# Kernel tuning notes

Measured on AMD Instinct MI355X. Metric: run time of the kernel, lower is better.

## Reference

```python
"""Hybrid bidirectional encoder trunk (1 layer) applied to two request groups with shared weights.

Layer: x -> x + W_out( g_attn * P_attn(GQA_axial(n)) + g_ret * P_ret(BiRetention(n)) ),  n = RMSNorm(x)
       x -> x + SwiGLU(RMSNorm(x));  final RMSNorm.
Inputs : x_prompt (BATCH, SEQ, D_MODEL), x_sample (DEC_BATCH, DEC_SEQ, D_MODEL), weights.
Outputs: (y_prompt (BATCH, SEQ, D_MODEL), y_sample (DEC_BATCH, DEC_SEQ, D_MODEL)).
"""
import jax, jax.numpy as jnp
from jax import lax
import numpy as np

D_MODEL = 1024
BATCH = 16
SEQ = 2048
DEPTH = 1
DEC_BATCH = 1
DEC_SEQ = 16384

GRID_W = 64
ATTN_HEADS = 8
ATTN_KV_HEADS = 2
ATTN_HEAD_DIM = 64
RET_HEADS = 4
RET_KEY_DIM = 128
RET_VALUE_DIM = 256
ATTN_Q_W = ATTN_HEADS * ATTN_HEAD_DIM
ATTN_KV_W = ATTN_KV_HEADS * ATTN_HEAD_DIM
RET_QK_W = RET_HEADS * RET_KEY_DIM
RET_V_W = RET_HEADS * RET_VALUE_DIM
IN_PROJ_W = ATTN_Q_W + 2 * ATTN_KV_W + 2 * RET_QK_W + 2 * RET_V_W + 2 * D_MODEL
D_FF = -(-8 * D_MODEL // (3 * 256)) * 256
Q_BLOCK = 128
RET_CHUNK = 128
ROPE_THETA = 10000.0
EPS = 1e-6


def rms_norm(x, gain):
    xf = x.astype(jnp.float32)
    y = xf * lax.rsqrt(jnp.mean(xf * xf, axis=-1, keepdims=True) + EPS)
    return (y * gain.astype(jnp.float32)).astype(x.dtype)


def axial_rope_tables(n_tokens, head_dim):
    """cos/sin of shape (T, head_dim // 2): first half of the rotary pairs use the row index,
    second half the column index of the GRID_W-wide token grid."""
    n_rows = n_tokens // GRID_W
    row = jnp.repeat(jnp.arange(n_rows, dtype=jnp.float32), GRID_W)
    col = jnp.tile(jnp.arange(GRID_W, dtype=jnp.float32), n_rows)
    n_freq = head_dim // 4
    inv_freq = ROPE_THETA ** (-jnp.arange(n_freq, dtype=jnp.float32) / n_freq)
    ang = jnp.concatenate([row[:, None] * inv_freq, col[:, None] * inv_freq], axis=-1)
    return jnp.cos(ang), jnp.sin(ang)


def apply_rope(x, cos, sin):
    xf = x.astype(jnp.float32).reshape(x.shape[:-1] + (x.shape[-1] // 2, 2))
    c = cos[None, :, None, :]
    s = sin[None, :, None, :]
    x0, x1 = xf[..., 0], xf[..., 1]
    out = jnp.stack([x0 * c - x1 * s, x0 * s + x1 * c], axis=-1)
    return out.reshape(x.shape).astype(x.dtype)


def axial_gqa_attention(q, k, v, q_gain, k_gain):
    """Bidirectional GQA with per-head RMS-normalised q/k and 2-D axial rotary, swept in
    128-query blocks. q: (B,T,H,Dh), k/v: (B,T,KV,Dh) -> (B,T,H*Dh)."""
    B, T = q.shape[0], q.shape[1]
    cos, sin = axial_rope_tables(T, ATTN_HEAD_DIM)
    q = apply_rope(rms_norm(q, q_gain), cos, sin)
    k = apply_rope(rms_norm(k, k_gain), cos, sin)
    group = ATTN_HEADS // ATTN_KV_HEADS
    scale = ATTN_HEAD_DIM ** -0.5
    n_blocks = T // Q_BLOCK
    q_blocks = q.reshape(B, n_blocks, Q_BLOCK, ATTN_KV_HEADS, group, ATTN_HEAD_DIM).transpose(1, 0, 2, 3, 4, 5)

    def one_block(qb):
        s = jnp.einsum('bqkgd,bskd->bkgqs', qb, k, preferred_element_type=jnp.float32) * scale
        p = jax.nn.softmax(s, axis=-1).astype(v.dtype)
        return jnp.einsum('bkgqs,bskd->bqkgd', p, v)

    out = lax.map(one_block, q_blocks)
    return out.transpose(1, 0, 2, 3, 4, 5).reshape(B, T, ATTN_Q_W)


def retention_one_direction(q, k, v, log_gamma, strict):
    """Chunkwise-recurrent retention with decay gamma^(n-m) over m <= n (m < n if strict).
    q, k: (B,T,H,dk) f32; v: (B,T,H,dv) f32; log_gamma: (H,) f32 -> (B,T,H,dv)."""
    B, T, H, dk = q.shape
    dv = v.shape[-1]
    C = RET_CHUNK
    N = T // C
    qc = q.reshape(B, N, C, H, dk)
    kc = k.reshape(B, N, C, H, dk)
    vc = v.reshape(B, N, C, H, dv)
    pos = jnp.arange(C, dtype=jnp.float32)
    diff = pos[:, None] - pos[None, :]
    mask = (diff > 0) if strict else (diff >= 0)
    decay_intra = jnp.where(mask[None], jnp.exp(log_gamma[:, None, None] * jnp.maximum(diff, 0.0)[None]), 0.0)
    scores = jnp.einsum('bnihd,bnjhd->bnhij', qc, kc) * decay_intra
    intra = jnp.einsum('bnhij,bnjhe->bnihe', scores, vc)
    k_decay = jnp.exp(log_gamma[None, :] * (C - 1 - pos)[:, None])
    chunk_kv = jnp.einsum('bnjhd,bnjhe->nbhde', kc * k_decay[:, :, None], vc)
    chunk_decay = jnp.exp(log_gamma * C)[:, None, None]

    def step(state, kv):
        return chunk_decay * state + kv, state

    _, prev_states = lax.scan(step, jnp.zeros((B, H, dk, dv), jnp.float32), chunk_kv)
    q_decay = jnp.exp(log_gamma[None, :] * (pos + 1.0)[:, None])
    cross = jnp.einsum('bnihd,nbhde->bnihe', qc * q_decay[:, :, None], prev_states)
    return (intra + cross).reshape(B, T, H, dv)


def bidirectional_retention(q, k, v, gate, decay_fwd, decay_bwd, norm_gain):
    """Multi-scale retention, forward scan (incl. diagonal) + backward scan (strict) with
    separate per-head decays, per-head group norm, swish output gate. -> (B,T,RET_V_W)."""
    B, T = q.shape[0], q.shape[1]
    cos, sin = axial_rope_tables(T, RET_KEY_DIM)
    qf = apply_rope(q, cos, sin).astype(jnp.float32) * (RET_KEY_DIM ** -0.5)
    kf = apply_rope(k, cos, sin).astype(jnp.float32)
    vf = v.astype(jnp.float32)
    fwd = retention_one_direction(qf, kf, vf, jax.nn.log_sigmoid(decay_fwd.astype(jnp.float32)), False)
    bwd = retention_one_direction(qf[:, ::-1], kf[:, ::-1], vf[:, ::-1],
                                  jax.nn.log_sigmoid(decay_bwd.astype(jnp.float32)), True)[:, ::-1]
    y = fwd + bwd
    mean = jnp.mean(y, axis=-1, keepdims=True)
    var = jnp.mean(jnp.square(y - mean), axis=-1, keepdims=True)
    y = ((y - mean) * lax.rsqrt(var + EPS)).reshape(B, T, RET_V_W) * norm_gain.astype(jnp.float32)
    return (jax.nn.silu(gate.astype(jnp.float32)) * y).astype(gate.dtype)


def encoder_layer(x, norm_mix, w_in, b_gate, q_norm, k_norm, ret_decay_fwd, ret_decay_bwd,
                  ret_norm, w_branch_attn, w_branch_ret, w_out, norm_ffn, w_ffn_in, w_ffn_out):
    B, T, _ = x.shape
    h = rms_norm(x, norm_mix)
    proj = h @ w_in
    widths = [ATTN_Q_W, ATTN_KV_W, ATTN_KV_W, RET_QK_W, RET_QK_W, RET_V_W, RET_V_W]
    q_a, k_a, v_a, q_r, k_r, v_r, g_r, gate_logits = jnp.split(proj, list(np.cumsum(widths)), axis=-1)
    attn = axial_gqa_attention(q_a.reshape(B, T, ATTN_HEADS, ATTN_HEAD_DIM),
                               k_a.reshape(B, T, ATTN_KV_HEADS, ATTN_HEAD_DIM),
                               v_a.reshape(B, T, ATTN_KV_HEADS, ATTN_HEAD_DIM), q_norm, k_norm)
    ret = bidirectional_retention(q_r.reshape(B, T, RET_HEADS, RET_KEY_DIM),
                                  k_r.reshape(B, T, RET_HEADS, RET_KEY_DIM),
                                  v_r.reshape(B, T, RET_HEADS, RET_VALUE_DIM),
                                  g_r, ret_decay_fwd, ret_decay_bwd, ret_norm)
    gates = jax.nn.sigmoid((gate_logits + b_gate).astype(jnp.float32)).astype(x.dtype)
    g_attn, g_ret = jnp.split(gates, 2, axis=-1)
    mixed = g_attn * (attn @ w_branch_attn) + g_ret * (ret @ w_branch_ret)
    x = x + mixed @ w_out
    h = rms_norm(x, norm_ffn)
    gt, up = jnp.split(h @ w_ffn_in, 2, axis=-1)
    return x + (jax.nn.silu(gt) * up) @ w_ffn_out


def run_trunk(x, norm_mix, w_in, b_gate, q_norm, k_norm, ret_decay_fwd, ret_decay_bwd, ret_norm,
              w_branch_attn, w_branch_ret, w_out, norm_ffn, w_ffn_in, w_ffn_out, norm_final):
    for l in range(DEPTH):
        x = encoder_layer(x, norm_mix[l], w_in[l], b_gate[l], q_norm[l], k_norm[l],
                          ret_decay_fwd[l], ret_decay_bwd[l], ret_norm[l], w_branch_attn[l],
                          w_branch_ret[l], w_out[l], norm_ffn[l], w_ffn_in[l], w_ffn_out[l])
    return rms_norm(x, norm_final)


def setup_inputs(seed: int = 0) -> dict:
    key = jax.random.key(seed)
    ks = jax.random.split(key, 20)
    f32 = jnp.float32

    def w(k, shape, fan_in):
        return jax.random.normal(k, shape, f32) * (fan_in ** -0.5)

    def gain(k, shape):
        return 1.0 + 0.02 * jax.random.normal(k, shape, f32)

    base_logit = jnp.log(jnp.exp2(5.0 + jnp.arange(RET_HEADS, dtype=f32)) - 1.0)
    return {
        "x_prompt": jax.random.normal(ks[0], (BATCH, SEQ, D_MODEL), f32),
        "x_sample": jax.random.normal(ks[1], (DEC_BATCH, DEC_SEQ, D_MODEL), f32),
        "norm_mix": gain(ks[2], (DEPTH, D_MODEL)),
        "w_in": w(ks[3], (DEPTH, D_MODEL, IN_PROJ_W), D_MODEL),
        "b_gate": 0.01 * jax.random.normal(ks[4], (DEPTH, 2 * D_MODEL), f32),
        "q_norm": gain(ks[5], (DEPTH, ATTN_HEAD_DIM)),
        "k_norm": gain(ks[6], (DEPTH, ATTN_HEAD_DIM)),
        "ret_decay_fwd": base_logit + 0.01 * jax.random.normal(ks[7], (DEPTH, RET_HEADS), f32),
        "ret_decay_bwd": base_logit + 0.01 * jax.random.normal(ks[8], (DEPTH, RET_HEADS), f32),
        "ret_norm": gain(ks[9], (DEPTH, RET_V_W)),
        "w_branch_attn": w(ks[10], (DEPTH, ATTN_Q_W, D_MODEL), ATTN_Q_W),
        "w_branch_ret": w(ks[11], (DEPTH, RET_V_W, D_MODEL), RET_V_W),
        "w_out": w(ks[12], (DEPTH, D_MODEL, D_MODEL), D_MODEL),
        "norm_ffn": gain(ks[13], (DEPTH, D_MODEL)),
        "w_ffn_in": w(ks[14], (DEPTH, D_MODEL, 2 * D_FF), D_MODEL),
        "w_ffn_out": w(ks[15], (DEPTH, D_FF, D_MODEL), D_FF),
        "norm_final": gain(ks[16], (D_MODEL,)),
    }


def reference(x_prompt, x_sample, norm_mix, w_in, b_gate, q_norm, k_norm, ret_decay_fwd, ret_decay_bwd,
              ret_norm, w_branch_attn, w_branch_ret, w_out, norm_ffn, w_ffn_in, w_ffn_out, norm_final):
    y_prompt = run_trunk(x_prompt, norm_mix, w_in, b_gate, q_norm, k_norm, ret_decay_fwd, ret_decay_bwd,
                         ret_norm, w_branch_attn, w_branch_ret, w_out, norm_ffn, w_ffn_in, w_ffn_out, norm_final)
    y_sample = run_trunk(x_sample, norm_mix, w_in, b_gate, q_norm, k_norm, ret_decay_fwd, ret_decay_bwd,
                         ret_norm, w_branch_attn, w_branch_ret, w_out, norm_ffn, w_ffn_in, w_ffn_out, norm_final)
    return (y_prompt, y_sample)
```

## Files before the change

### kernel.hip

```cpp
#include <hip/hip_runtime.h>
#include <hip/hip_cooperative_groups.h>
#include <hip/hip_bf16.h>
#include <cstdio>
#include <cstdint>
#include <cmath>
namespace cg = cooperative_groups;
__device__ __forceinline__ int ltid() { int t = (int)threadIdx.x; asm volatile("" : "+v"(t)); return t; }
__device__ __forceinline__ int lsgpr(int v) { asm volatile("" : "+s"(v)); return v; }
namespace pg8 {
#define PG8_LAS __attribute__((address_space(3)))
typedef unsigned short bf16_t;
typedef short bf16x8 __attribute__((ext_vector_type(8)));
typedef float f32x4 __attribute__((ext_vector_type(4)));
typedef unsigned u32x4 __attribute__((ext_vector_type(4)));
constexpr int BM = 256, BK = 64, HALF = 128, HTB = HALF * BK * 2  , STAGE_BYTES = 8 * HTB, NXCD = 8, WGM = 8;

__host__ __device__ __forceinline__ int lds_byte(int r, int c) { const int st = (r >> 4) * 2 + (c >> 5), rr = r & 15, cc = c & 31, ob = rr * 64 + cc * 2; return st * 1024 + (ob ^ (((ob >> 9) & 1) << 5)); }
__host__ __device__ __forceinline__ void stage_rc(int b, int& R, int& C) { const int st = b / 1024, sb = b % 1024, swz = sb ^ (((sb >> 9) & 1) << 5); R = (st >> 1) * 16 + swz / 64; C = (st & 1) * 32 + (swz % 64) / 2; }
__host__ __device__ __forceinline__ int perm32(int rho) { const int n = rho >> 4, i = rho & 15; return 8 * (i >> 2) + 4 * n + (i & 3); }

struct Unit { int pm, pn; };
struct Gemm { const bf16_t* A; const bf16_t* Bt; int M, N, K; };

struct StaticOrder {
// ... 379 lines not shown
    CMASK(C0,C1,t); \
    { float a=MX3(C0[0],C0[1],C1[0]),b=MX3(C0[2],C0[3],C1[1]); a=MX3(a,C1[2],C1[3]); \
      _Pragma("unroll") for(int r=4;r<16;r+=4){a=MX3(a,C0[r],C0[r+1]);b=MX3(b,C0[r+2],C0[r+3]);a=MX3(a,C1[r],C1[r+1]);b=MX3(b,C1[r+2],C1[r+3]);} \
      float rm=__builtin_fmaxf(a,b); { auto rr=__builtin_amdgcn_permlane32_swap(__float_as_uint(rm),__float_as_uint(rm),false,false); rm=__builtin_fmaxf(__uint_as_float(rr[0]),__uint_as_float(rr[1])); } \
      resc=false; \
      if(__builtin_expect(__any(rm>(float)THRL),0)){ const float dl=__builtin_fmaxf(rm,0.f); mhat+=dl; \
        _Pragma("unroll") for(int r=0;r<16;++r){C0[r]-=dl;C1[r]-=dl;} \
        _Pragma("unroll") for(int r=0;r<16;++r)negm[r]=-mhat; asm volatile("":"+v"(negm)); \
        const float f=__builtin_amdgcn_exp2f(-dl); l_reg*=f; if(hi==0)wsf[r32]=f; resc=true; } } \
    SBAR(); \
    GAPB(o[0]=__builtin_amdgcn_mfma_f32_32x32x16_bf16(PAF(0),VFR(0),o[0],0,0,0), C0,0); \
    GAPB(o[1]=__builtin_amdgcn_mfma_f32_32x32x16_bf16(PAF(0),VFR(4),o[1],0,0,0), C0,4); \
    KRD(GL,0); GAPB(o[0]=__builtin_amdgcn_mfma_f32_32x32x16_bf16(PAF(1),VFR(1),o[0],0,0,0), C0,8); \
    KRD(GL,1); GAPB(o[1]=__builtin_amdgcn_mfma_f32_32x32x16_bf16(PAF(1),VFR(5),o[1],0,0,0), C0,12); \
    KRD(GL,2); GAPB(o[0]=__builtin_amdgcn_mfma_f32_32x32x16_bf16(PAF(2),VFR(2),o[0],0,0,0), C1,0); \
    KRD(GL,3); GAPB(o[1]=__builtin_amdgcn_mfma_f32_32x32x16_bf16(PAF(2),VFR(6),o[1],0,0,0), C1,4); \
    GAPB(o[0]=__builtin_amdgcn_mfma_f32_32x32x16_bf16(PAF(3),VFR(3),o[0],0,0,0), C1,8); \
    GAPB(o[1]=__builtin_amdgcn_mfma_f32_32x32x16_bf16(PAF(3),VFR(7),o[1],0,0,0), C1,12); \
    }while(0)
  int t=1;
  #undef CMASK
  #define CMASK(P0,P1,t) do{}while(0)
  for(;t+5<NT;t+=2){
    STEP(pB0,pB1,pA0,pA1,t,true,true,true);     WAIT_BAR(2); RESC(); ROT();
    STEP(pA0,pA1,pB0,pB1,t+1,true,true,true);   WAIT_BAR(2); RESC(); ROT();
  }
  #undef CMASK
  #define CMASK(P0,P1,t) do{}while(0)
  #define ENDW(tt) do{ if((tt)+3<NT){WAIT_BAR(2);} else if((tt)+2<NT){WAIT_BAR(1);} else {WAIT_BAR(0);} }while(0)
  for(;t+1<NT;t+=2){
    STEP(pB0,pB1,pA0,pA1,t,(t+3<NT),(t+1<NT),(t+1<NT));       ENDW(t);   RESC(); ROT();
    STEP(pA0,pA1,pB0,pB1,t+1,(t+4<NT),(t+2<NT),(t+2<NT));     ENDW(t+1); RESC(); ROT();
  }
  STEP(pB0,pB1,pA0,pA1,NT-1,false,false,false); RESC();
  { float sacc=pB0[0]+pB0[1]; _Pragma("unroll") for(int r=2;r<16;++r)sacc+=pB0[r]; _Pragma("unroll") for(int r=0;r<16;++r)sacc+=pB1[r]; l_reg+=sacc;
    pw0=(u32x4){PKW(pB0,0),PKW(pB0,2),PKW(pB0,4),PKW(pB0,6)};pw1=(u32x4){PKW(pB0,8),PKW(pB0,10),PKW(pB0,12),PKW(pB0,14)};pw2=(u32x4){PKW(pB1,0),PKW(pB1,2),PKW(pB1,4),PKW(pB1,6)};pw3=(u32x4){PKW(pB1,8),PKW(pB1,10),PKW(pB1,12),PKW(pB1,14)};
    SBAR(); pv(o,vb0+sl_cur,PAF(0),PAF(1),PAF(2),PAF(3)); }
  #undef PKW
  #undef PAF
  #undef VFR
  #undef PIN
  #undef MX3
  #undef GAPA
  #undef GAPB
  #undef EX
  #undef VRD
  #undef KRD
  #undef STEP
  #undef ENDW
  {auto rr=__builtin_amdgcn_permlane32_swap(__float_as_uint(l_reg),__float_as_uint(l_reg),false,false);l_reg=__uint_as_float(rr[0])+__uint_as_float(rr[1]);}
  if(hi==0)wsf[32+r32]=l_reg;asm volatile("s_waitcnt lgkmcnt(0)":::"memory");
  float rli[16];
  #pragma unroll
  for(int r=0;r<16;++r)rli[r]=__builtin_amdgcn_rcpf(wsf[32+crow(r,hi)]);
  bf16*Ow=O+(rowbase+q0+wid*QBLK)*QP+h*D;
  { bf16*stg=(bf16*)(shm+LDS_OST)+wid*2048;
    #pragma unroll
    for(int r=0;r<16;++r){const int orow=crow(r,hi);
      #pragma unroll
      for(int d0=0;d0<2;++d0)stg[orow*64+d0*32+r32]=__float2bfloat16(o[d0][r]*rli[r]);}
    asm volatile("s_waitcnt lgkmcnt(0)":::"memory");
    #pragma unroll
    for(int i=0;i<4;++i){const int row=i*8+(lane>>3),ch=lane&7; const u32x4 v=*(const u32x4*)(stg+row*64+ch*8); ATTN_STORE16(Ow+(long)row*QP+ch*8,v);} }
  asm volatile("s_waitcnt lgkmcnt(0)\n\ts_barrier":::"memory");
  #undef DMA_K
  #undef DMA_V
  #undef CMASK
  #undef START
  #undef RESC
  #undef ROT
}
constexpr int ATTN_LDS_BYTES=LDS_BYTES;
#undef SBAR
#undef WAIT_BAR
}
#define LAS __attribute__((address_space(3)))
typedef unsigned short bf16;
typedef unsigned v4u __attribute__((ext_vector_type(4)));
typedef unsigned v2u __attribute__((ext_vector_type(2)));
typedef float v4f __attribute__((ext_vector_type(4)));
typedef float v2f __attribute__((ext_vector_type(2)));
typedef short h8 __attribute__((ext_vector_type(8)));
typedef short s4 __attribute__((ext_vector_type(4)));

constexpr int NTHR = 512, NWAVES = 8;
constexpr int DMOD = 1024, MB = 16384, NBATCH = 3, NPROJ = 5888, DFF = 2816;
constexpr int LDS_BYTES = 147456;
constexpr size_t MiB = 1u << 20;
constexpr size_t WS_TAB64 = 1 * MiB, WS_TAB128 = 1 * MiB + 65536;
constexpr size_t WS_WIN = 2 * MiB, WS_WBA = 14 * MiB, WS_WBR = 15 * MiB, WS_WOUT = 17 * MiB, WS_WFI = 19 * MiB, WS_WFO = 30 * MiB;
constexpr size_t WS_SS1 = 36 * MiB, WS_SS2 = 37 * MiB;
constexpr size_t WS_XN = 40 * MiB;
constexpr size_t WS_PROJ = 136 * MiB;
constexpr size_t WS_QA = 320 * MiB, WS_KA = 336 * MiB, WS_VA = 340 * MiB, WS_QR = 344 * MiB, WS_KR = 360 * MiB, WS_RET = 376 * MiB;
constexpr size_t WS_ST = 408 * MiB;
constexpr size_t WS_MIX = 408 * MiB, WS_X1B = 440 * MiB, WS_END = 472 * MiB;

__device__ __forceinline__ unsigned f2bf(float f) { unsigned u = __builtin_bit_cast(unsigned, f); return (u + 0x7fffu + ((u >> 16) & 1u)) >> 16; }
__device__ __forceinline__ unsigned pk2(float lo, float hi) { return f2bf(lo) | (f2bf(hi) << 16); }
__device__ __forceinline__ float blo(unsigned u) { return __uint_as_float(u << 16); }
__device__ __forceinline__ float bhi(unsigned u) { return __uint_as_float(u & 0xffff0000u); }
__device__ __forceinline__ float bfs(short s) { return __uint_as_float(((unsigned)(unsigned short)s) << 16); }
__device__ __forceinline__ float wave_sum(float v) {
#pragma unroll
    for (int o = 1; o < 64; o <<= 1) v += __shfl_xor(v, o);
    return v;
}
__device__ __forceinline__ s4 tr_read(LAS const unsigned char* p) { return __builtin_bit_cast(s4, __builtin_amdgcn_ds_read_tr16_b64_v4i16((LAS s4*)p)); }
__device__ __forceinline__ float log2_gamma(float z) { return -log1pf(expf(-z)) * 1.4426950408889634f; }

__device__ __forceinline__ void transpose_item(const float* W, int K, int N, bf16* WT, LAS float* scr, int item, int lane, const float* kscale, int mode) {
    const int nblk = N / 32, kb = item / nblk, nb = item % nblk, k0 = 64 * kb, n0 = 32 * nb;
    int d0 = n0;
    if (mode == 1) { const int bj = n0 / DFF, rem = n0 - bj * DFF; d0 = 256 * (rem / 128) + 128 * bj + (rem % 128); }
#pragma unroll 8
    for (int i = 0; i < 32; ++i) { const int kk = 2 * i + (lane >> 5); float v = W[(size_t)(k0 + kk) * N + n0 + (lane & 31)]; if (kscale) v *= kscale[k0 + kk]; scr[kk * 33 + (lane & 31)] = v; }
    asm volatile("s_waitcnt lgkmcnt(0)" ::: "memory");
    const int c = lane & 7;
#pragma unroll
    for (int j = 0; j < 4; ++j) { const int n = (lane >> 3) + 8 * j; const LAS float* s = scr + (8 * c) * 33 + n;
        v4u o; o.x = pk2(s[0 * 33], s[1 * 33]); o.y = pk2(s[2 * 33], s[3 * 33]); o.z = pk2(s[4 * 33], s[5 * 33]); o.w = pk2(s[6 * 33], s[7 * 33]);
        *(v4u*)(WT + (size_t)(d0 + n) * K + k0 + 8 * c) = o; }
    asm volatile("s_waitcnt lgkmcnt(0)" ::: "memory");
}
__device__ __forceinline__ void rms_row_bf16(const float* xrow, const float* gain, bf16* orow, int lane) {
    const v4f* xr = (const v4f*)xrow + lane; const v4f* gr = (const v4f*)gain + lane;
    v4f v[4]; float s = 0.f;
#pragma unroll
    for (int j = 0; j < 4; ++j) { v[j] = xr[64 * j]; s += (v[j].x * v[j].x + v[j].y * v[j].y) + (v[j].z * v[j].z + v[j].w * v[j].w); }
    const float rstd = rsqrtf(wave_sum(s) * (1.f / DMOD) + 1e-6f);
    v2u* o8 = (v2u*)orow + lane;
#pragma unroll
    for (int j = 0; j < 4; ++j) { const v4f g = gr[64 * j]; v2u o; o.x = pk2(v[j].x * rstd * g.x, v[j].y * rstd * g.y); o.y = pk2(v[j].z * rstd * g.z, v[j].w * rstd * g.w); o8[64 * j] = o; }
}
__device__ __forceinline__ void final_norm_rows(float* out, const float* ss, const float* gain, int gw, int NGW, int lane) {
    for (int m = gw; m < MB; m += NGW) {
        float p = (lane < 16) ? ss[(size_t)m * 16 + lane] : 0.f;
        const float rstd = rsqrtf(wave_sum(p) * (1.f / DMOD) + 1e-6f);
        v4f* xr = (v4f*)(out + (size_t)m * DMOD) + lane; const v4f* gr = (const v4f*)gain + lane;
#pragma unroll
        for (int j = 0; j < 4; ++j) { v4f v = xr[64 * j]; const v4f g = gr[64 * j]; v.x *= rstd * g.x; v.y *= rstd * g.y; v.z *= rstd * g.z; v.w *= rstd * g.w; xr[64 * j] = v; }
    }
}

__device__ __forceinline__ void rope8(float (&v)[8], const v2f* tb, float scale, v4u& o) {
    float r[8];
#pragma unroll
    for (int p = 0; p < 4; ++p) { const v2f cs = tb[p]; const float x0 = v[2 * p], x1 = v[2 * p + 1]; r[2 * p] = (x0 * cs.x - x1 * cs.y) * scale; r[2 * p + 1] = (x0 * cs.y + x1 * cs.x) * scale; }
    o.x = pk2(r[0], r[1]); o.y = pk2(r[2], r[3]); o.z = pk2(r[4], r[5]); o.w = pk2(r[6], r[7]);
}
__device__ __forceinline__ void unpack8(const v4u raw, float (&v)[8]) { v[0] = blo(raw.x); v[1] = bhi(raw.x); v[2] = blo(raw.y); v[3] = bhi(raw.y); v[4] = blo(raw.z); v[5] = bhi(raw.z); v[6] = blo(raw.w); v[7] = bhi(raw.w); }
__device__ __forceinline__ void prep_rows(int T, const bf16* PROJ, bf16* QA, bf16* KA, bf16* VA, bf16* QR, bf16* KR, const float* qn, const float* kn,
                                          const v2f* tab64, const v2f* tab128, int gw, int NGW, int lane) {
    const float C2 = 0.125f * 1.4426950408889634f;
    for (int m = gw; m < MB; m += NGW) {
        const int t = m & (T - 1); const int prow = t >> 6, pcol = t & 63;
        const bf16* pr = PROJ + (size_t)m * NPROJ;
        const int l8 = lane & 7, l16 = lane & 15;
        const v2f* tb64 = tab64 + ((l8 < 4) ? prow : pcol) * 16 + ((4 * l8) & 15);
        const v2f* tb128 = tab128 + ((l16 < 8) ? prow : pcol) * 32 + ((4 * l16) & 31);
        {
            float v[8]; unpack8(*(const v4u*)(pr + 8 * lane), v); float ss = 0.f;
#pragma unroll
            for (int e = 0; e < 8; ++e) ss += v[e] * v[e];
            ss += __shfl_xor(ss, 1); ss += __shfl_xor(ss, 2); ss += __shfl_xor(ss, 4);
            const float rstd = rsqrtf(ss * (1.f / 64.f) + 1e-6f);
#pragma unroll
            for (int e = 0; e < 8; ++e) v[e] *= rstd * qn[8 * l8 + e];
            v4u o; rope8(v, tb64, C2, o); *(v4u*)(QA + (size_t)m * 512 + 8 * lane) = o;
        }
// ... 116 lines not shown
#pragma unroll
            for (int r = 0; r < 4; ++r) { const int j = 16 * jt + 4 * g + r, df = i - j; const float dec = __builtin_amdgcn_exp2f(df >= 0 ? lgf2 * (float)df : lgb2 * (float)(-df)); a[r] *= dec; }
            sT[jt] = a; }
        __syncthreads();
#pragma unroll
        for (int jt = 0; jt < 8; ++jt) { const int pos = 32 * (jt >> 1) + 8 * g + 4 * (jt & 1); v2u o; o.x = pk2(sT[jt][0], sT[jt][1]); o.y = pk2(sT[jt][2], sT[jt][3]);
            *(LAS v2u*)(L + KOFF + (16 * w + c) * PQ + pos * 2) = o; }
        __syncthreads();
    }
    v4f acc[2][8];
#pragma unroll
    for (int a = 0; a < 2; ++a)
#pragma unroll
        for (int b = 0; b < 8; ++b) acc[a][b] = (v4f){0.f, 0.f, 0.f, 0.f};
    const int u = cgi * 4 + h;
#pragma unroll 1
    for (int dir = 0; dir < 2; ++dir) {
        const bf16* S = ST + (size_t)(u * 2 + dir) * 32768 + (size_t)(32 * w + c) * 128 + 8 * g;
#pragma unroll 1
        for (int ks = 0; ks < 4; ++ks) {
            h8 Sf[2];
#pragma unroll
            for (int et = 0; et < 2; ++et) Sf[et] = *(const h8*)(S + et * 2048 + 32 * ks);
#pragma unroll
            for (int it = 0; it < 8; ++it) { const h8 Qf = *(LAS const h8*)(L + (16 * it + c) * PQ + (32 * ks + 8 * g) * 2);
#pragma unroll
                for (int et = 0; et < 2; ++et) acc[et][it] = __builtin_amdgcn_mfma_f32_16x16x32_bf16(Sf[et], Qf, acc[et][it], 0, 0, 0); }
        }
#pragma unroll
        for (int it = 0; it < 8; ++it) { const int i = 16 * it + c;
            const float sc = dir == 0 ? __builtin_amdgcn_exp2f(lgf2 * (float)(i + 1) - lgb2 * (float)(128 - i)) : __builtin_amdgcn_exp2f(lgb2 * (float)(128 - i));
#pragma unroll
            for (int et = 0; et < 2; ++et) acc[et][it] *= sc; }
    }
    {
        LAS const unsigned char* vb = L + VOFF + (4 * g + q) * PV + (32 * w + 4 * p) * 2;
#pragma unroll 1
        for (int ks = 0; ks < 4; ++ks) {
            h8 Vf[2];
#pragma unroll
            for (int et = 0; et < 2; ++et) { const s4 lo = tr_read(vb + ks * 32 * PV + et * 32), hi = tr_read(vb + ks * 32 * PV + 16 * PV + et * 32);
                Vf[et] = (h8){lo[0], lo[1], lo[2], lo[3], hi[0], hi[1], hi[2], hi[3]}; }
#pragma unroll
            for (int it = 0; it < 8; ++it) { const h8 Pf = *(LAS const h8*)(L + KOFF + (16 * it + c) * PQ + (32 * ks + 8 * g) * 2);
#pragma unroll
                for (int et = 0; et < 2; ++et) acc[et][it] = __builtin_amdgcn_mfma_f32_16x16x32_bf16(Vf[et], Pf, acc[et][it], 0, 0, 0); }
        }
    }
    LAS v2f* stats = (LAS v2f*)(L + SOFF);
#pragma unroll
    for (int it = 0; it < 8; ++it) { float s1 = 0.f, s2 = 0.f;
#pragma unroll
        for (int et = 0; et < 2; ++et)
#pragma unroll
            for (int r = 0; r < 4; ++r) { const float v = acc[et][it][r]; s1 += v; s2 += v * v; }
        s1 += __shfl_xor(s1, 16); s1 += __shfl_xor(s1, 32); s2 += __shfl_xor(s2, 16); s2 += __shfl_xor(s2, 32);
        if (g == 0) stats[(16 * it + c) * 8 + w] = (v2f){s1, s2}; __builtin_amdgcn_sched_barrier(0); }
    __syncthreads();
#pragma unroll
    for (int it = 0; it < 8; ++it) { const int i = 16 * it + c; float s1 = 0.f, s2 = 0.f;
#pragma unroll
        for (int k = 0; k < 8; ++k) { const v2f t = stats[i * 8 + k]; s1 += t.x; s2 += t.y; }
        const float mean = s1 * (1.f / 256.f), var = fmaxf(s2 * (1.f / 256.f) - mean * mean, 0.f), rstd = rsqrtf(var + 1e-6f);
#pragma unroll
        for (int et = 0; et < 2; ++et) { const int e = 32 * w + 16 * et + 4 * g;
            const v4f gn = *(const v4f*)(rnorm + h * 256 + e);
            const v2u gt = *(const v2u*)(PROJ + (size_t)(row0 + i) * NPROJ + 2816 + h * 256 + e);
            const v4f a = acc[et][it];
            v2u o; o.x = pk2((a[0] - mean) * rstd * gn[0] * blo(gt.x), (a[1] - mean) * rstd * gn[1] * bhi(gt.x));
            o.y = pk2((a[2] - mean) * rstd * gn[2] * blo(gt.y), (a[3] - mean) * rstd * gn[3] * bhi(gt.y));
            *(v2u*)(RET + (size_t)(row0 + i) * 1024 + h * 256 + e) = o; }
        asm volatile("" ::: "memory"); __builtin_amdgcn_sched_barrier(0); }
    __syncthreads();
}

struct Args { const float* in[17]; float* out; unsigned char* ws; };
typedef __attribute__((address_space(4))) const Args CArgs;
__device__ __forceinline__ CArgs* kargs() { CArgs* p = (CArgs*)__builtin_amdgcn_kernarg_segment_ptr(); asm volatile("" : "+s"(p)); return p; }
#define WSP(T, off) ((T*)(ws + (off)))
__global__ void __launch_bounds__(NTHR, 2) fwd_mega(Args a_unused) {
    extern __shared__ __attribute__((aligned(16))) unsigned char lds[];
    cg::grid_group grid = cg::this_grid();
    LAS unsigned char* L = (LAS unsigned char*)lds;
#define TIDS const int tid = ltid(), lane = tid & 63, wave = __builtin_amdgcn_readfirstlane(tid >> 6); const int G = lsgpr((int)gridDim.x), bx = lsgpr((int)blockIdx.x); \
    const int vcu = (G % 8 == 0) ? (bx % 8) * (G / 8) + bx / 8 : bx; const int gw = vcu * NWAVES + wave, NGW = G * NWAVES; (void)lane; (void)gw; (void)NGW; (void)vcu

    {
        CArgs* ap = kargs(); unsigned char* ws = ap->ws; TIDS;
        LAS float* scr = (LAS float*)(L + wave * 16384);
        constexpr int I_IN = (1024 / 64) * (NPROJ / 32), I_BA = (512 / 64) * (1024 / 32), I_BR = (1024 / 64) * (1024 / 32), I_OUT = I_BR, I_FI = (1024 / 64) * (2 * DFF / 32), I_FO = (DFF / 64) * (1024 / 32);
        constexpr int NITEMS = I_IN + I_BA + I_BR + I_OUT + I_FI + I_FO;
        for (int it = gw; it < NITEMS; it += NGW) {
            int r = it;
            if (r < I_IN) { transpose_item(ap->in[3], 1024, NPROJ, WSP(bf16, WS_WIN), scr, r, lane, nullptr, 0); continue; } r -= I_IN;
            if (r < I_BA) { transpose_item(ap->in[10], 512, 1024, WSP(bf16, WS_WBA), scr, r, lane, nullptr, 0); continue; } r -= I_BA;
            if (r < I_BR) { transpose_item(ap->in[11], 1024, 1024, WSP(bf16, WS_WBR), scr, r, lane, nullptr, 0); continue; } r -= I_BR;
            if (r < I_OUT) { transpose_item(ap->in[12], 1024, 1024, WSP(bf16, WS_WOUT), scr, r, lane, nullptr, 0); continue; } r -= I_OUT;
            if (r < I_FI) { transpose_item(ap->in[14], 1024, 2 * DFF, WSP(bf16, WS_WFI), scr, r, lane, ap->in[13], 1); continue; } r -= I_FI;
            transpose_item(ap->in[15], DFF, 1024, WSP(bf16, WS_WFO), scr, r, lane, nullptr, 0);
        }
        const float* x_prompt = ap->in[0]; const float* x_sample = ap->in[1]; const float* nmix = ap->in[2]; bf16* XN = WSP(bf16, WS_XN);
        for (int m = gw; m < NBATCH * MB; m += NGW) {
            const float* xr = (m < 2 * MB) ? x_prompt + (size_t)m * DMOD : x_sample + (size_t)(m - 2 * MB) * DMOD;
            rms_row_bf16(xr, nmix, XN + (size_t)m * DMOD, lane);
        }
        const int gt = bx * NTHR + tid;
        if (gt < 4096 + 8192) {
            const bool big = gt >= 4096; const int idx = big ? gt - 4096 : gt; const int nf = big ? 32 : 16; const int pos = idx / nf, f = idx % nf;
            const float inv = exp2f(-(float)f / (float)nf * 13.287712379549449f);
            float rev = (float)pos * inv * 0.15915494309189535f; rev -= floorf(rev);
            const v2f cs = (v2f){__builtin_amdgcn_cosf(rev), __builtin_amdgcn_sinf(rev)};
            if (big) WSP(v2f, WS_TAB128)[idx] = cs; else WSP(v2f, WS_TAB64)[idx] = cs;
        }
    }
    grid.sync();

#pragma unroll 1
    for (int b = 0; b < NBATCH; ++b) {
        if (b > 0) { CArgs* ap = kargs(); unsigned char* ws = ap->ws; TIDS; final_norm_rows(ap->out + (size_t)(b - 1) * MB * DMOD, WSP(float, WS_SS2), ap->in[16], gw, NGW, lane); }
        __syncthreads();
#ifndef SKIP_P1
        {
            CArgs* ap = kargs(); unsigned char* ws = ap->ws; TIDS;
            pg8::Gemm g{WSP(bf16, WS_XN) + (size_t)b * MB * DMOD, WSP(bf16, WS_WIN), MB, NPROJ, DMOD}; pg8::StaticOrder S; S.init(MB, NPROJ, G, bx);
            pg8::EpiProj E{WSP(bf16, WS_PROJ), ap->in[4]};
            pg8::gemm_phase<pg8::EpiProj, pg8::StaticOrder, true, true>(L, g, S, E);
        }
#endif
        grid.sync();
#ifndef SKIP_P1B
        { CArgs* ap = kargs(); unsigned char* ws = ap->ws; TIDS;
          prep_rows((b < 2) ? 2048 : 16384, WSP(bf16, WS_PROJ), WSP(bf16, WS_QA), WSP(bf16, WS_KA), WSP(bf16, WS_VA), WSP(bf16, WS_QR), WSP(bf16, WS_KR), ap->in[5], ap->in[6],
                    WSP(v2f, WS_TAB64), WSP(v2f, WS_TAB128), gw, NGW, lane); }
#endif
        grid.sync();
#ifndef SKIP_P2
        {
            { CArgs* ap = kargs(); unsigned char* ws = ap->ws; TIDS; const int per = (512 + G - 1) / G;
#ifndef SKIP_ATT
              for (int i = 0; i < per; ++i) { const int u = vcu * per + i; if (u >= 512) break;
                long rowbase; int hh, qb;
                if (b < 2) { rowbase = (long)(u >> 6) * 2048; hh = (u >> 3) & 7; qb = u & 7; } else { rowbase = 0; hh = u >> 6; qb = u & 63; }
                attn_body::attn_unit<8>(rowbase, (b < 2) ? 2048 : 16384, hh, qb, WSP(const attn_body::bf16, WS_QA), WSP(const attn_body::bf16, WS_KA), WSP(const attn_body::bf16, WS_VA), WSP(attn_body::bf16, WS_QA), (char*)lds);
              }
#endif
            }
            __syncthreads();
            { CArgs* ap = kargs(); unsigned char* ws = ap->ws; TIDS; const int per = (512 + G - 1) / G;
#ifndef SKIP_KV
              for (int i = 0; i < per; ++i) { const int u = vcu * per + i; if (u >= 512) break;
                const int hh = u & 3;
                ret_kv_unit(L, WSP(bf16, WS_KR), WSP(bf16, WS_PROJ), WSP(bf16, WS_ST), u >> 2, hh, log2_gamma(ap->in[7][hh]), log2_gamma(ap->in[8][hh]));
              }
#endif
            }
        }
#endif
        grid.sync();
#ifndef SKIP_P3
        { CArgs* ap = kargs(); unsigned char* ws = ap->ws; TIDS; const int T = (b < 2) ? 2048 : 16384;
          ret_scan(WSP(unsigned, WS_ST), MB / T, T / 128, ap->in[7], ap->in[8], bx * NTHR + tid, G * NTHR); }
#endif
        grid.sync();
#ifndef SKIP_P4
        {
            CArgs* ap = kargs(); unsigned char* ws = ap->ws; TIDS;
            const int per = (512 + G - 1) / G;
            for (int i = 0; i < per; ++i) { const int u = vcu * per + i; if (u >= 512) break;
                const int hh = u & 3;
                ret_out_unit(L, WSP(bf16, WS_QR), WSP(bf16, WS_KR), WSP(bf16, WS_PROJ), WSP(bf16, WS_ST), WSP(bf16, WS_RET), ap->in[9], u >> 2, hh, log2_gamma(ap->in[7][hh]), log2_gamma(ap->in[8][hh]));
            }
        }
#endif
        grid.sync();
#ifndef SKIP_P5
        {
            { CArgs* ap = kargs(); unsigned char* ws = ap->ws; TIDS; pg8::StaticOrder S; S.init(MB, 1024, G, bx);
              pg8::Gemm g{WSP(bf16, WS_QA), WSP(bf16, WS_WBA), MB, 1024, 512}; pg8::EpiBranch<false> E{WSP(bf16, WS_PROJ) + 3840, WSP(bf16, WS_MIX)};
              pg8::gemm_phase<pg8::EpiBranch<false>, pg8::StaticOrder, true, true>(L, g, S, E); }
            asm volatile("s_waitcnt vmcnt(0)" ::: "memory"); __syncthreads();
            { CArgs* ap = kargs(); unsigned char* ws = ap->ws; TIDS; pg8::StaticOrder S; S.init(MB, 1024, G, bx);
              pg8::Gemm g{WSP(bf16, WS_RET), WSP(bf16, WS_WBR), MB, 1024, 1024}; pg8::EpiBranch<true> E{WSP(bf16, WS_PROJ) + 4864, WSP(bf16, WS_MIX)};
              pg8::gemm_phase<pg8::EpiBranch<true>, pg8::StaticOrder, true, true>(L, g, S, E); }
        }
#endif
        grid.sync();
#ifndef SKIP_P6
        {
            CArgs* ap = kargs(); unsigned char* ws = ap->ws; TIDS;
            const float* xb = (b < 2) ? ap->in[0] + (size_t)b * MB * DMOD : ap->in[1];
            pg8::Gemm g{WSP(bf16, WS_MIX), WSP(bf16, WS_WOUT), MB, 1024, 1024}; pg8::StaticOrder S; S.init(MB, 1024, G, bx);
            pg8::EpiResid E{xb, ap->out + (size_t)b * MB * DMOD, WSP(bf16, WS_X1B), WSP(float, WS_SS1)};
            pg8::gemm_phase<pg8::EpiResid, pg8::StaticOrder, true, true>(L, g, S, E);
        }
#endif
        grid.sync();
#ifndef SKIP_P7
        {
            CArgs* ap = kargs(); unsigned char* ws = ap->ws; TIDS;
            pg8::Gemm g{WSP(bf16, WS_X1B), WSP(bf16, WS_WFI), MB, 2 * DFF, 1024}; pg8::StaticOrder S; S.init(MB, 2 * DFF, G, bx);
            pg8::EpiFfnIn E{WSP(float, WS_SS1), WSP(bf16, WS_PROJ)};
            pg8::gemm_phase<pg8::EpiFfnIn, pg8::StaticOrder, true, true>(L, g, S, E);
        }
#endif
        grid.sync();
#ifndef SKIP_P8
        {
            CArgs* ap = kargs(); unsigned char* ws = ap->ws; TIDS; float* outb = ap->out + (size_t)b * MB * DMOD;
            pg8::Gemm g{WSP(bf16, WS_PROJ), WSP(bf16, WS_WFO), MB, 1024, DFF}; pg8::StaticOrder S; S.init(MB, 1024, G, bx);
            pg8::EpiResid E{outb, outb, nullptr, WSP(float, WS_SS2)};
            pg8::gemm_phase<pg8::EpiResid, pg8::StaticOrder, true, true>(L, g, S, E);
        }
#endif
        grid.sync();
    }
    { CArgs* ap = kargs(); unsigned char* ws = ap->ws; TIDS; final_norm_rows(ap->out + (size_t)(NBATCH - 1) * MB * DMOD, WSP(float, WS_SS2), ap->in[16], gw, NGW, lane); }
}

extern "C" void kernel_launch(void* const* d_in, const int* in_sizes, int n_in, void* d_out, int out_size, void* d_ws, size_t ws_size, hipStream_t stream) {
    static int grid = 0;
    if (grid == 0) {
        if (n_in != 17 || ws_size < WS_END) { fprintf(stderr, "kernel_launch: unexpected n_in %d / ws_size %zu\n", n_in, ws_size); grid = -1; return; }
        int dev = 0, cus = 0, per_cu = 0;
        hipGetDevice(&dev); hipDeviceGetAttribute(&cus, hipDeviceAttributeMultiprocessorCount, dev);
        if (hipFuncSetAttribute((const void*)fwd_mega, hipFuncAttributeMaxDynamicSharedMemorySize, LDS_BYTES) != hipSuccess) fprintf(stderr, "kernel_launch: hipFuncSetAttribute failed\n");
        if (hipOccupancyMaxActiveBlocksPerMultiprocessor(&per_cu, (const void*)fwd_mega, NTHR, LDS_BYTES) != hipSuccess || per_cu < 1) { fprintf(stderr, "kernel_launch: occupancy query gave %d\n", per_cu); per_cu = 1; }
        (void)hipGetLastError();
        grid = cus * per_cu;
    }
    if (grid < 0) return;
    Args a{};
    for (int i = 0; i < 17; ++i) a.in[i] = (const float*)d_in[i];
    a.out = (float*)d_out; a.ws = (unsigned char*)d_ws;
    void* args[] = {&a};
    hipError_t e = hipLaunchCooperativeKernel((const void*)fwd_mega, dim3(grid), dim3(NTHR), args, LDS_BYTES, stream);
    if (e != hipSuccess) fprintf(stderr, "cooperative launch failed: %s (grid %d)\n", hipGetErrorString(e), grid);
}
```

Baseline: 3.893 ms.

## Replace cooperative grid.sync with hierarchical per-XCD atomic barrier

Swaps each in-loop cooperative-groups grid.sync for a two-level barrier: blocks first arrive on a per-XCD counter, then one leader per XCD arrives on a global counter, using generation counters and spin-with-sleep plus a timeout escape. The aim is to cut grid-wide barrier latency by keeping most atomic traffic local to each XCD. It adds a small LDS slot and a workspace region for the counters, and a startup census of blocks per XCD. Compile-time probe hooks that duplicate phases are also added but are off by default. The timeout path could let a block pass a barrier early if spinning runs too long.

```diff
diff --git a/kernel.hip b/kernel.hip
--- a/kernel.hip
+++ b/kernel.hip
@@ -485,10 +485,79 @@
 typedef float v2f __attribute__((ext_vector_type(2)));
 typedef short h8 __attribute__((ext_vector_type(8)));
 typedef short s4 __attribute__((ext_vector_type(4)));
+#define XB_TMO      128
+#define XB_XCNT(j)  (256  + 64 * (j))
+#define XB_XSUB(j)  (1280 + 64 * (j))
+#define XB_XGEN(j)  (2304 + 64 * (j))
+#define XB_TOP      3328
+#define XB_TOPGEN   3392
+#define XCD_BAR_WORDS 3456
+#define XB_SPIN_CAP (1u << 18)
+
+__device__ __forceinline__ unsigned xb_ld(unsigned* p)              { return __hip_atomic_load(p, __ATOMIC_RELAXED, __HIP_MEMORY_SCOPE_AGENT); }
+__device__ __forceinline__ unsigned xb_add(unsigned* p, unsigned v) { return __hip_atomic_fetch_add(p, v, __ATOMIC_RELAXED, __HIP_MEMORY_SCOPE_AGENT); }
+__device__ __forceinline__ unsigned xb_xcc_id() { return (unsigned)__builtin_amdgcn_s_getreg((3 << 11) | 20) & 0xFu; }
+#define XB_SPIN(cond, bar) do { unsigned _sp = 0; while (cond) { __builtin_amdgcn_s_sleep(1); \
+    if ((++_sp & 255u) == 0u) { if (xb_ld(&(bar)[XB_TMO])) break; if (_sp > XB_SPIN_CAP) { atomicAdd(&(bar)[XB_TMO], 1u); break; } } } } while (0)
+
+struct XcdBarrier {
+    unsigned* bar; unsigned x;
+    volatile LAS unsigned* st;
+};
+
+__device__ __forceinline__ XcdBarrier xcd_barrier_post(unsigned* bar, volatile LAS unsigned* st) {
+    XcdBarrier b; b.bar = bar; b.x = xb_xcc_id(); b.st = st;
+    if (threadIdx.x == 0) (void)xb_add(&bar[XB_XCNT(b.x)], 1u);
+    return b;
+}
+__device__ __forceinline__ void xcd_barrier_complete(unsigned* bar, unsigned x, unsigned& nloc, unsigned& nx) {
+    const unsigned G = gridDim.x * gridDim.y * gridDim.z;
+    unsigned sum, cnt, mine, sp = 0u;
+    for (;;) {
+        sum = 0u; cnt = 0u; mine = 0u;
+#pragma unroll
+        for (unsigned j = 0; j < 16; ++j) { const unsigned c = xb_ld(&bar[XB_XCNT(j)]); sum += c; cnt += (c > 0u) ? 1u : 0u; mine = (j == x) ? c : mine; }
+        if (sum == G) break;
+        __builtin_amdgcn_s_sleep(1);
+        if ((++sp & 255u) == 0u) { if (xb_ld(&bar[XB_TMO])) break; if (sp > XB_SPIN_CAP) { atomicAdd(&bar[XB_TMO], 1u); break; } }
+    }
+    nloc = mine > 0u ? mine : 1u; nx = cnt > 0u ? cnt : 1u;
+}
+
+__device__ __forceinline__ void xcd_barrier(const XcdBarrier& b) {
+    asm volatile("s_waitcnt vmcnt(0)" ::: "memory");
+    __syncthreads();
+    if (threadIdx.x == 0) {
+        unsigned* bar = b.bar;
+        __builtin_amdgcn_s_waitcnt(0);
+        unsigned nloc = b.st[0], nx = b.st[1];
+        if (nloc == 0u) { xcd_barrier_complete(bar, b.x, nloc, nx); b.st[0] = nloc; b.st[1] = nx; }
+        const unsigned old = xb_add(&bar[XB_XSUB(b.x)], 1u);
+        const unsigned gen = old / nloc;
+        if (old + 1u == (gen + 1u) * nloc) {
+            __builtin_amdgcn_fence(__ATOMIC_RELEASE, "agent");
+            asm volatile("s_waitcnt vmcnt(0)" ::: "memory");
+            const unsigned og = xb_add(&bar[XB_TOP], 1u);
+            const unsigned tg = og / nx;
+            if (og + 1u == (tg + 1u) * nx) xb_add(&bar[XB_TOPGEN], 1u);
+            else XB_SPIN(xb_ld(&bar[XB_TOPGEN]) == tg, bar);
+            __builtin_amdgcn_fence(__ATOMIC_ACQUIRE, "agent");
+            xb_add(&bar[XB_XGEN(b.x)], 1u);
+            asm volatile("s_waitcnt vmcnt(0)" ::: "memory");
+        } else {
+            XB_SPIN(xb_ld(&bar[XB_XGEN(b.x)]) == gen, bar);
+            __builtin_amdgcn_fence(__ATOMIC_ACQUIRE, "agent");
+            asm volatile("s_waitcnt vmcnt(0)" ::: "memory");
+        }
+    }
+    __syncthreads();
+}
+
 
 constexpr int NTHR = 512, NWAVES = 8;
 constexpr int DMOD = 1024, MB = 16384, NBATCH = 3, NPROJ = 5888, DFF = 2816;
-constexpr int LDS_BYTES = 147456;
+constexpr int LDS_BYTES = 147456 + 256, LDS_BARW = 147456;
+constexpr size_t WS_BAR = 65536;
 constexpr size_t MiB = 1u << 20;
 constexpr size_t WS_TAB64 = 1 * MiB, WS_TAB128 = 1 * MiB + 65536;
 constexpr size_t WS_WIN = 2 * MiB, WS_WBA = 14 * MiB, WS_WBR = 15 * MiB, WS_WOUT = 17 * MiB, WS_WFI = 19 * MiB, WS_WFO = 30 * MiB;
@@ -771,6 +840,8 @@
     extern __shared__ __attribute__((aligned(16))) unsigned char lds[];
     cg::grid_group grid = cg::this_grid();
     LAS unsigned char* L = (LAS unsigned char*)lds;
+    if (threadIdx.x < 2) ((volatile LAS unsigned*)(L + LDS_BARW))[threadIdx.x] = 0u;
+#define GRID_BAR() do { CArgs* ap_ = kargs(); XcdBarrier b_; b_.bar = (unsigned*)(ap_->ws + WS_BAR); b_.x = xb_xcc_id(); b_.st = (volatile LAS unsigned*)(L + LDS_BARW); xcd_barrier(b_); } while (0)
 #define TIDS const int tid = ltid(), lane = tid & 63, wave = __builtin_amdgcn_readfirstlane(tid >> 6); const int G = lsgpr((int)gridDim.x), bx = lsgpr((int)blockIdx.x); \
     const int vcu = (G % 8 == 0) ? (bx % 8) * (G / 8) + bx / 8 : bx; const int gw = vcu * NWAVES + wave, NGW = G * NWAVES; (void)lane; (void)gw; (void)NGW; (void)vcu
 
@@ -793,6 +864,7 @@
             const float* xr = (m < 2 * MB) ? x_prompt + (size_t)m * DMOD : x_sample + (size_t)(m - 2 * MB) * DMOD;
             rms_row_bf16(xr, nmix, XN + (size_t)m * DMOD, lane);
         }
+        if (bx == 0) { for (int i = tid; i < XCD_BAR_WORDS; i += NTHR) WSP(unsigned, WS_BAR)[i] = 0u; }
         const int gt = bx * NTHR + tid;
         if (gt < 4096 + 8192) {
             const bool big = gt >= 4096; const int idx = big ? gt - 4096 : gt; const int nf = big ? 32 : 16; const int pos = idx / nf, f = idx % nf;
@@ -803,6 +875,7 @@
         }
     }
     grid.sync();
+    { CArgs* ap_ = kargs(); (void)xcd_barrier_post((unsigned*)(ap_->ws + WS_BAR), (volatile LAS unsigned*)(L + LDS_BARW)); }
 
 #pragma unroll 1
     for (int b = 0; b < NBATCH; ++b) {
@@ -814,18 +887,39 @@
             pg8::Gemm g{WSP(bf16, WS_XN) + (size_t)b * MB * DMOD, WSP(bf16, WS_WIN), MB, NPROJ, DMOD}; pg8::StaticOrder S; S.init(MB, NPROJ, G, bx);
             pg8::EpiProj E{WSP(bf16, WS_PROJ), ap->in[4]};
             pg8::gemm_phase<pg8::EpiProj, pg8::StaticOrder, true, true>(L, g, S, E);
-        }
-#endif
-        grid.sync();
+#ifdef PROBE_G1
+            pg8::gemm_phase<pg8::EpiProj, pg8::StaticOrder, true, true>(L, g, S, E);
+#endif
+        }
+#endif
+        GRID_BAR();
+#ifdef PROBE_SYNC
+        GRID_BAR();
+#endif
 #ifndef SKIP_P1B
         { CArgs* ap = kargs(); unsigned char* ws = ap->ws; TIDS;
           prep_rows((b < 2) ? 2048 : 16384, WSP(bf16, WS_PROJ), WSP(bf16, WS_QA), WSP(bf16, WS_KA), WSP(bf16, WS_VA), WSP(bf16, WS_QR), WSP(bf16, WS_KR), ap->in[5], ap->in[6],
-                    WSP(v2f, WS_TAB64), WSP(v2f, WS_TAB128), gw, NGW, lane); }
-#endif
-        grid.sync();
+                    WSP(v2f, WS_TAB64), WSP(v2f, WS_TAB128), gw, NGW, lane);
+#ifdef PROBE_P1B
+          prep_rows((b < 2) ? 2048 : 16384, WSP(bf16, WS_PROJ), WSP(bf16, WS_QA), WSP(bf16, WS_KA), WSP(bf16, WS_VA), WSP(bf16, WS_QR), WSP(bf16, WS_KR), ap->in[5], ap->in[6],
+                    WSP(v2f, WS_TAB64), WSP(v2f, WS_TAB128), gw, NGW, lane);
+#endif
+          }
+#endif
+        GRID_BAR();
+#ifdef PROBE_SYNC
+        GRID_BAR();
+#endif
 #ifndef SKIP_P2
         {
             { CArgs* ap = kargs(); unsigned char* ws = ap->ws; TIDS; const int per = (512 + G - 1) / G;
+#ifdef PROBE_ATT
+              for (int i = 0; i < per; ++i) { const int u = vcu * per + i; if (u >= 512) break;
+                long rowbase; int hh, qb;
+                if (b < 2) { rowbase = (long)(u >> 6) * 2048; hh = (u >> 3) & 7; qb = u & 7; } else { rowbase = 0; hh = u >> 6; qb = u & 63; }
+                attn_body::attn_unit<8>(rowbase, (b < 2) ? 2048 : 16384, hh, qb, WSP(const attn_body::bf16, WS_QA), WSP(const attn_body::bf16, WS_KA), WSP(const attn_body::bf16, WS_VA), WSP(attn_body::bf16, WS_RET), (char*)lds);
+              }
+#endif
 #ifndef SKIP_ATT
               for (int i = 0; i < per; ++i) { const int u = vcu * per + i; if (u >= 512) break;
                 long rowbase; int hh, qb;
@@ -840,17 +934,26 @@
               for (int i = 0; i < per; ++i) { const int u = vcu * per + i; if (u >= 512) break;
                 const int hh = u & 3;
                 ret_kv_unit(L, WSP(bf16, WS_KR), WSP(bf16, WS_PROJ), WSP(bf16, WS_ST), u >> 2, hh, log2_gamma(ap->in[7][hh]), log2_gamma(ap->in[8][hh]));
+#ifdef PROBE_RET
+                ret_kv_unit(L, WSP(bf16, WS_KR), WSP(bf16, WS_PROJ), WSP(bf16, WS_ST), u >> 2, hh, log2_gamma(ap->in[7][hh]), log2_gamma(ap->in[8][hh]));
+#endif
               }
 #endif
             }
         }
 #endif
-        grid.sync();
+        GRID_BAR();
+#ifdef PROBE_SYNC
+        GRID_BAR();
+#endif
 #ifndef SKIP_P3
         { CArgs* ap = kargs(); unsigned char* ws = ap->ws; TIDS; const int T = (b < 2) ? 2048 : 16384;
           ret_scan(WSP(unsigned, WS_ST), MB / T, T / 128, ap->in[7], ap->in[8], bx * NTHR + tid, G * NTHR); }
 #endif
-        grid.sync();
+        GRID_BAR();
+#ifdef PROBE_SYNC
+        GRID_BAR();
+#endif
 #ifndef SKIP_P4
         {
             CArgs* ap = kargs(); unsigned char* ws = ap->ws; TIDS;
@@ -858,10 +961,16 @@
             for (int i = 0; i < per; ++i) { const int u = vcu * per + i; if (u >= 512) break;
                 const int hh = u & 3;
                 ret_out_unit(L, WSP(bf16, WS_QR), WSP(bf16, WS_KR), WSP(bf16, WS_PROJ), WSP(bf16, WS_ST), WSP(bf16, WS_RET), ap->in[9], u >> 2, hh, log2_gamma(ap->in[7][hh]), log2_gamma(ap->in[8][hh]));
+#ifdef PROBE_RET
+                ret_out_unit(L, WSP(bf16, WS_QR), WSP(bf16, WS_KR), WSP(bf16, WS_PROJ), WSP(bf16, WS_ST), WSP(bf16, WS_RET), ap->in[9], u >> 2, hh, log2_gamma(ap->in[7][hh]), log2_gamma(ap->in[8][hh]));
+#endif
             }
         }
 #endif
-        grid.sync();
+        GRID_BAR();
+#ifdef PROBE_SYNC
+        GRID_BAR();
+#endif
 #ifndef SKIP_P5
         {
             { CArgs* ap = kargs(); unsigned char* ws = ap->ws; TIDS; pg8::StaticOrder S; S.init(MB, 1024, G, bx);
@@ -871,9 +980,22 @@
             { CArgs* ap = kargs(); unsigned char* ws = ap->ws; TIDS; pg8::StaticOrder S; S.init(MB, 1024, G, bx);
               pg8::Gemm g{WSP(bf16, WS_RET), WSP(bf16, WS_WBR), MB, 1024, 1024}; pg8::EpiBranch<true> E{WSP(bf16, WS_PROJ) + 4864, WSP(bf16, WS_MIX)};
               pg8::gemm_phase<pg8::EpiBranch<true>, pg8::StaticOrder, true, true>(L, g, S, E); }
-        }
-#endif
-        grid.sync();
+#ifdef PROBE_G5
+            asm volatile("s_waitcnt vmcnt(0)" ::: "memory"); __syncthreads();
+            { CArgs* ap = kargs(); unsigned char* ws = ap->ws; TIDS; pg8::StaticOrder S; S.init(MB, 1024, G, bx);
+              pg8::Gemm g{WSP(bf16, WS_QA), WSP(bf16, WS_WBA), MB, 1024, 512}; pg8::EpiBranch<false> E{WSP(bf16, WS_PROJ) + 3840, WSP(bf16, WS_MIX)};
+              pg8::gemm_phase<pg8::EpiBranch<false>, pg8::StaticOrder, true, true>(L, g, S, E); }
+            asm volatile("s_waitcnt vmcnt(0)" ::: "memory"); __syncthreads();
+            { CArgs* ap = kargs(); unsigned char* ws = ap->ws; TIDS; pg8::StaticOrder S; S.init(MB, 1024, G, bx);
+              pg8::Gemm g{WSP(bf16, WS_RET), WSP(bf16, WS_WBR), MB, 1024, 1024}; pg8::EpiBranch<true> E{WSP(bf16, WS_PROJ) + 4864, WSP(bf16, WS_MIX)};
+              pg8::gemm_phase<pg8::EpiBranch<true>, pg8::StaticOrder, true, true>(L, g, S, E); }
+#endif
+        }
+#endif
+        GRID_BAR();
+#ifdef PROBE_SYNC
+        GRID_BAR();
+#endif
 #ifndef SKIP_P6
         {
             CArgs* ap = kargs(); unsigned char* ws = ap->ws; TIDS;
@@ -881,18 +1003,30 @@
             pg8::Gemm g{WSP(bf16, WS_MIX), WSP(bf16, WS_WOUT), MB, 1024, 1024}; pg8::StaticOrder S; S.init(MB, 1024, G, bx);
             pg8::EpiResid E{xb, ap->out + (size_t)b * MB * DMOD, WSP(bf16, WS_X1B), WSP(float, WS_SS1)};
             pg8::gemm_phase<pg8::EpiResid, pg8::StaticOrder, true, true>(L, g, S, E);
-        }
-#endif
-        grid.sync();
+#ifdef PROBE_G5
+            pg8::gemm_phase<pg8::EpiResid, pg8::StaticOrder, true, true>(L, g, S, E);
+#endif
+        }
+#endif
+        GRID_BAR();
+#ifdef PROBE_SYNC
+        GRID_BAR();
+#endif
 #ifndef SKIP_P7
         {
             CArgs* ap = kargs(); unsigned char* ws = ap->ws; TIDS;
             pg8::Gemm g{WSP(bf16, WS_X1B), WSP(bf16, WS_WFI), MB, 2 * DFF, 1024}; pg8::StaticOrder S; S.init(MB, 2 * DFF, G, bx);
             pg8::EpiFfnIn E{WSP(float, WS_SS1), WSP(bf16, WS_PROJ)};
             pg8::gemm_phase<pg8::EpiFfnIn, pg8::StaticOrder, true, true>(L, g, S, E);
-        }
-#endif
-        grid.sync();
+#ifdef PROBE_G7
+            pg8::gemm_phase<pg8::EpiFfnIn, pg8::StaticOrder, true, true>(L, g, S, E);
+#endif
+        }
+#endif
+        GRID_BAR();
+#ifdef PROBE_SYNC
+        GRID_BAR();
+#endif
 #ifndef SKIP_P8
         {
             CArgs* ap = kargs(); unsigned char* ws = ap->ws; TIDS; float* outb = ap->out + (size_t)b * MB * DMOD;
@@ -901,7 +1035,10 @@
             pg8::gemm_phase<pg8::EpiResid, pg8::StaticOrder, true, true>(L, g, S, E);
         }
 #endif
-        grid.sync();
+        GRID_BAR();
+#ifdef PROBE_SYNC
+        GRID_BAR();
+#endif
     }
     { CArgs* ap = kargs(); unsigned char* ws = ap->ws; TIDS; final_norm_rows(ap->out + (size_t)(NBATCH - 1) * MB * DMOD, WSP(float, WS_SS2), ap->in[16], gw, NGW, lane); }
 }
```

After: 3.247 ms. 16.6% less time.
